# Kernel optimization log

Measured on AMD Instinct MI355X. Metric: run time of the kernel, lower is better.

The kernel has to match this reference:

```python
import jax, jax.numpy as jnp
from jax import lax

D_MODEL = 1024
BATCH = 4
SEQ = 4096
DEPTH = 2
DEC_BATCH = 128
DEC_SEQ = 1
PAST_LEN = 8192

N_MIXERS = 2
HEAD_DIM = 64
RWKV_HEADS = D_MODEL // HEAD_DIM
DECAY_LORA = 64
AAA_LORA = 64
GATE_LORA = 128
N_MIX_VEC = 6
ATT_HEADS = D_MODEL // HEAD_DIM
KV_HEADS = 4
GROUP = ATT_HEADS // KV_HEADS
WINDOW = 128
ATT_BLOCK = 128
ROPE_DIM = HEAD_DIM // 4
ROPE_THETA = 500000.0
D_FF = 4 * D_MODEL
N_RWKV = (DEPTH + N_MIXERS - 1) // N_MIXERS
N_ATTN = DEPTH // N_MIXERS
NORM_EPS = 1e-6
LNX_EPS = 64e-5
N_ADA = 6


def rms_norm(x, g):
    xf = x.astype(jnp.float32)
    y = xf * lax.rsqrt(jnp.mean(xf * xf, axis=-1, keepdims=True) + NORM_EPS)
    return (y * g.astype(jnp.float32)).astype(x.dtype)


def ada_params(c, w, b):
    m = jax.nn.silu(c) @ w + b
    m = m.reshape(c.shape[0], N_ADA, 1, D_MODEL)
    return [m[:, i] for i in range(N_ADA)]


def pre_norm(x, g, shift, scale):
    return rms_norm(x, g) * (1 + scale) + shift


def rope_partial(x, pos):
    half = ROPE_DIM // 2
    inv_freq = ROPE_THETA ** (-jnp.arange(half, dtype=jnp.float32) / half)
    ang = pos.astype(jnp.float32)[:, None] * inv_freq[None, :]
    cos = jnp.cos(ang)[:, None, :]
    sin = jnp.sin(ang)[:, None, :]
    xf = x[..., :ROPE_DIM].astype(jnp.float32)
    x1, x2 = xf[..., :half], xf[..., half:]
    rot = jnp.concatenate([x1 * cos - x2 * sin, x2 * cos + x1 * sin], axis=-1).astype(x.dtype)
    return jnp.concatenate([rot, x[..., ROPE_DIM:]], axis=-1)


def sink_softmax(scores, sink):
    s = sink[:, :, None, None]
    m = jnp.maximum(jnp.max(scores, axis=-1, keepdims=True), s)
    p = jnp.exp(scores - m)
    return p / (jnp.sum(p, axis=-1, keepdims=True) + jnp.exp(s - m))


def sq_relu_mlp(h, w_up, w_down):
    return jnp.square(jax.nn.relu(h @ w_up)) @ w_down


def wkv7_step(state, inp):
    r_t, w_t, k_t, v_t, a_t, b_t = inp
    sa = jnp.einsum('bhij,bhj->bhi', state, a_t)
    state = (state * w_t[:, :, None, :] + sa[..., None] * b_t[:, :, None, :]
             + v_t[..., None] * k_t[:, :, None, :])
    y = jnp.einsum('bhij,bhj->bhi', state, r_t)
    return state, y


def rwkv7_time_mix(h, shift_prev, wkv_prev, mix, w_r, w_k, w_v, w_o, w0, w1, w2,
                   a0, a1, a2, g1, g2, k_k, k_a, r_k, lnx_g, lnx_b):
    B, S, D = h.shape
    H, N = RWKV_HEADS, HEAD_DIM
    f32 = jnp.float32
    prev = jnp.concatenate([shift_prev[:, None, :].astype(h.dtype), h[:, :-1]], axis=1)
    xx = prev - h
    xr, xw, xk, xv, xa, xg = [h + xx * mix[i] for i in range(N_MIX_VEC)]
    r = xr @ w_r
    k = xk @ w_k
    v = xv @ w_v
    w = -jax.nn.softplus(-(w0 + jnp.tanh(xw @ w1) @ w2)) - 0.5
    a = jax.nn.sigmoid(a0 + (xa @ a1) @ a2)
    g = jax.nn.sigmoid(xg @ g1) @ g2
    heads = lambda t: t.reshape(B, S, H, N).astype(f32)
    kk = heads(k * k_k)
    kk = kk / jnp.maximum(jnp.sqrt(jnp.sum(kk * kk, axis=-1, keepdims=True)), 1e-12)
    k = k * (1 + (a - 1) * k_a)
    r_h, k_h, v_h, a_h = heads(r), heads(k), heads(v), heads(a)
    decay = jnp.exp(-jnp.exp(heads(w)))
    seq_first = lambda t: jnp.moveaxis(t, 1, 0)
    xs = tuple(seq_first(t) for t in (r_h, decay, k_h, v_h, -kk, kk * a_h))
    state, y = lax.scan(wkv7_step, wkv_prev.astype(f32), xs)
    y = jnp.moveaxis(y, 0, 1)
    mu = jnp.mean(y, axis=-1, keepdims=True)
    var = jnp.mean(jnp.square(y - mu), axis=-1, keepdims=True)
    y = ((y - mu) * lax.rsqrt(var + LNX_EPS) * lnx_g.astype(f32).reshape(H, N)
         + lnx_b.astype(f32).reshape(H, N))
    bonus = jnp.sum(r_h * k_h * r_k.astype(f32), axis=-1, keepdims=True) * v_h
    out = ((y + bonus).reshape(B, S, D).astype(h.dtype) * g) @ w_o
    return out, h[:, -1], state.astype(wkv_prev.dtype)


def qkv_proj(h, w_qkv, b_qkv, pos):
    B, S, _ = h.shape
    qkv = h @ w_qkv + b_qkv
    nq, nk = ATT_HEADS * HEAD_DIM, KV_HEADS * HEAD_DIM
    q = qkv[..., :nq].reshape(B, S, ATT_HEADS, HEAD_DIM)
    k = qkv[..., nq:nq + nk].reshape(B, S, KV_HEADS, HEAD_DIM)
    v = qkv[..., nq + nk:].reshape(B, S, KV_HEADS, HEAD_DIM)
    return rope_partial(q, pos), rope_partial(k, pos), v


def swa_prompt(h, w_qkv, b_qkv, w_o, sink):
    B, S, _ = h.shape
    pos = jnp.arange(S, dtype=jnp.int32)
    q, k, v = qkv_proj(h, w_qkv, b_qkv, pos)
    nb = S // ATT_BLOCK
    qb = q.reshape(B, nb, ATT_BLOCK, KV_HEADS, GROUP, HEAD_DIM)
    kb = k.reshape(B, nb, ATT_BLOCK, KV_HEADS, HEAD_DIM)
    vb = v.reshape(B, nb, ATT_BLOCK, KV_HEADS, HEAD_DIM)

    def with_prev(t):
        prev = jnp.concatenate([jnp.zeros_like(t[:, :1]), t[:, :-1]], axis=1)
        return jnp.concatenate([prev, t], axis=2)

    kw, vw = with_prev(kb), with_prev(vb)
    scores = jnp.einsum('bnqkgd,bnskd->bnkgqs', qb, kw,
                        preferred_element_type=jnp.float32) * (HEAD_DIM ** -0.5)
    blk = jnp.arange(nb, dtype=jnp.int32)[:, None, None]
    qpos = blk * ATT_BLOCK + jnp.arange(ATT_BLOCK, dtype=jnp.int32)[None, :, None]
    kpos = (blk - 1) * ATT_BLOCK + jnp.arange(2 * ATT_BLOCK, dtype=jnp.int32)[None, None, :]
    mask = (kpos <= qpos) & (kpos >= qpos - WINDOW) & (kpos >= 0)
    scores = jnp.where(mask[None, :, None, None], scores, -jnp.inf)
    probs = sink_softmax(scores, sink.astype(jnp.float32).reshape(KV_HEADS, GROUP)).astype(h.dtype)
    o = jnp.einsum('bnkgqs,bnskd->bnqkgd', probs, vw).reshape(B, S, ATT_HEADS * HEAD_DIM)
    w_keep = min(WINDOW, S)
    return o @ w_o, k[:, S - w_keep:], v[:, S - w_keep:]


def swa_sample(h, k_buf, v_buf, w_qkv, b_qkv, w_o, sink):
    B, S, _ = h.shape
    W = k_buf.shape[1]
    qpos = PAST_LEN + jnp.arange(S, dtype=jnp.int32)
    q, k, v = qkv_proj(h, w_qkv, b_qkv, qpos)
    k_all = jnp.concatenate([k_buf.astype(k.dtype), k], axis=1)
    v_all = jnp.concatenate([v_buf.astype(v.dtype), v], axis=1)
    kpos = jnp.concatenate([PAST_LEN - W + jnp.arange(W, dtype=jnp.int32), qpos])
    mask = (kpos[None, :] <= qpos[:, None]) & (kpos[None, :] >= qpos[:, None] - WINDOW)
    qg = q.reshape(B, S, KV_HEADS, GROUP, HEAD_DIM)
    scores = jnp.einsum('bqkgd,bskd->bkgqs', qg, k_all,
                        preferred_element_type=jnp.float32) * (HEAD_DIM ** -0.5)
    scores = jnp.where(mask, scores, -jnp.inf)
    probs = sink_softmax(scores, sink.astype(jnp.float32).reshape(KV_HEADS, GROUP)).astype(h.dtype)
    o = jnp.einsum('bkgqs,bskd->bqkgd', probs, v_all).reshape(B, S, ATT_HEADS * HEAD_DIM)
    return o @ w_o, k_all[:, S:], v_all[:, S:]


def setup_inputs(seed: int = 0) -> dict:
    key = jax.random.key(seed)
    ks = iter(jax.random.split(key, 64))
    f32 = jnp.float32

    def nrm(shape, scale):
        return jax.random.normal(next(ks), shape, f32) * scale

    def uni(shape, lo, hi):
        return jax.random.uniform(next(ks), shape, f32, lo, hi)

    D, H, N = D_MODEL, RWKV_HEADS, HEAD_DIM
    w_buf = min(WINDOW, PAST_LEN)
    qkv_out = (ATT_HEADS + 2 * KV_HEADS) * HEAD_DIM
    return {
        'x_prompt': nrm((BATCH, SEQ, D), 1.0),
        'x_sample': nrm((DEC_BATCH, DEC_SEQ, D), 1.0),
        'c_prompt': nrm((BATCH, D), 1.0),
        'c_sample': nrm((DEC_BATCH, D), 1.0),
        'state_wkv': nrm((N_RWKV, DEC_BATCH, H, N, N), 0.3),
        'state_shift': nrm((N_RWKV, DEC_BATCH, D), 1.0),
        'cache_k': nrm((N_ATTN, DEC_BATCH, w_buf, KV_HEADS, HEAD_DIM), 1.0),
        'cache_v': nrm((N_ATTN, DEC_BATCH, w_buf, KV_HEADS, HEAD_DIM), 1.0),
        'norm1_g': 1.0 + nrm((DEPTH, D), 0.05),
        'norm2_g': 1.0 + nrm((DEPTH, D), 0.05),
        'ada_w': nrm((DEPTH, D, N_ADA * D), 0.5 * D ** -0.5),
        'ada_b': nrm((DEPTH, N_ADA * D), 0.02),
        'mlp_up': nrm((DEPTH, D, D_FF), D ** -0.5),
        'mlp_down': nrm((DEPTH, D_FF, D), D_FF ** -0.5),
        'final_g': 1.0 + nrm((D,), 0.05),
        'rw_mix': uni((N_RWKV, N_MIX_VEC, D), 0.0, 1.0),
        'rw_wr': nrm((N_RWKV, D, D), D ** -0.5),
        'rw_wk': nrm((N_RWKV, D, D), D ** -0.5),
        'rw_wv': nrm((N_RWKV, D, D), D ** -0.5),
        'rw_wo': nrm((N_RWKV, D, D), D ** -0.5),
        'rw_w0': uni((N_RWKV, D), -6.0, 1.0),
        'rw_w1': nrm((N_RWKV, D, DECAY_LORA), D ** -0.5),
        'rw_w2': nrm((N_RWKV, DECAY_LORA, D), 0.5 * DECAY_LORA ** -0.5),
        'rw_a0': nrm((N_RWKV, D), 0.5),
        'rw_a1': nrm((N_RWKV, D, AAA_LORA), D ** -0.5),
        'rw_a2': nrm((N_RWKV, AAA_LORA, D), 0.5 * AAA_LORA ** -0.5),
        'rw_g1': nrm((N_RWKV, D, GATE_LORA), D ** -0.5),
        'rw_g2': nrm((N_RWKV, GATE_LORA, D), GATE_LORA ** -0.5),
        'rw_kk': 0.85 + nrm((N_RWKV, D), 0.05),
        'rw_ka': 1.0 + nrm((N_RWKV, D), 0.05),
        'rw_rk': nrm((N_RWKV, H, N), 0.1),
        'rw_lnx_g': 1.0 + nrm((N_RWKV, D), 0.05),
        'rw_lnx_b': nrm((N_RWKV, D), 0.02),
        'at_wqkv': nrm((N_ATTN, D, qkv_out), D ** -0.5),
        'at_bqkv': nrm((N_ATTN, qkv_out), 0.02),
        'at_wo': nrm((N_ATTN, ATT_HEADS * HEAD_DIM, D), (ATT_HEADS * HEAD_DIM) ** -0.5),
        'at_sink': nrm((N_ATTN, ATT_HEADS), 1.0),
    }


def reference(x_prompt, x_sample, c_prompt, c_sample, state_wkv, state_shift, cache_k, cache_v,
              norm1_g, norm2_g, ada_w, ada_b, mlp_up, mlp_down, final_g,
              rw_mix, rw_wr, rw_wk, rw_wv, rw_wo, rw_w0, rw_w1, rw_w2, rw_a0, rw_a1, rw_a2,
              rw_g1, rw_g2, rw_kk, rw_ka, rw_rk, rw_lnx_g, rw_lnx_b,
              at_wqkv, at_bqkv, at_wo, at_sink):
    xp, xs = x_prompt, x_sample
    bp = xp.shape[0]
    wkv_p, wkv_s, sh_p, sh_s = [], [], [], []
    k_p, k_s, v_p, v_s = [], [], [], []
    for i in range(DEPTH):
        mp = ada_params(c_prompt, ada_w[i], ada_b[i])
        ms = ada_params(c_sample, ada_w[i], ada_b[i])
        hp = pre_norm(xp, norm1_g[i], mp[0], mp[1])
        hs = pre_norm(xs, norm1_g[i], ms[0], ms[1])
        j = i // N_MIXERS
        if i % N_MIXERS == 0:
            prm = (rw_mix[j], rw_wr[j], rw_wk[j], rw_wv[j], rw_wo[j], rw_w0[j], rw_w1[j], rw_w2[j],
                   rw_a0[j], rw_a1[j], rw_a2[j], rw_g1[j], rw_g2[j], rw_kk[j], rw_ka[j], rw_rk[j],
                   rw_lnx_g[j], rw_lnx_b[j])
            zero_shift = jnp.zeros((bp, D_MODEL), hp.dtype)
            zero_wkv = jnp.zeros((bp, RWKV_HEADS, HEAD_DIM, HEAD_DIM), hp.dtype)
            op, shift_new_p, wkv_new_p = rwkv7_time_mix(hp, zero_shift, zero_wkv, *prm)
            os_, shift_new_s, wkv_new_s = rwkv7_time_mix(hs, state_shift[j], state_wkv[j], *prm)
            sh_p.append(shift_new_p)
# ... rest of the reference not shown
```

## Files before the change

kernel.hip:

```cpp
#include <hip/hip_runtime.h>
#include <hip/hip_cooperative_groups.h>
#include <cstdio>
namespace cg = cooperative_groups;

typedef unsigned short u16;
typedef __attribute__((ext_vector_type(8))) short bf16x8;
typedef __attribute__((ext_vector_type(4))) float f32x4;

constexpr int NP = 16384, MROWS = 16512, MPAD = 16640;
constexpr int NTHR = 512;
constexpr size_t MEG = 1048576;
constexpr int LDH = 1088, LDU = 4160;

constexpr size_t O_Y = 0, O_WKVP = 16908288, O_WKVS = 17170432, O_SHP = 25559040, O_SHS = 25563136,
                 O_KP = 25694208, O_KS = 25825280, O_VP = 30019584, O_VS = 30150656;

constexpr size_t WT_WR = 0, WT_WK = WT_WR + 1024 * LDH, WT_WV = WT_WK + 1024 * LDH, WT_WO = WT_WV + 1024 * LDH,
                 WT_W1 = WT_WO + 1024 * LDH, WT_A1 = WT_W1 + 64 * LDH, WT_G1 = WT_A1 + 64 * LDH, WT_W2 = WT_G1 + 128 * LDH,
                 WT_A2 = WT_W2 + 65536, WT_G2 = WT_A2 + 65536, WT_UP0 = WT_G2 + 131072, WT_DN0 = WT_UP0 + 4096 * LDH,
                 WT_QKV = WT_DN0 + 1024 * LDU, WT_WO1 = WT_QKV + 1536 * LDH, WT_UP1 = WT_WO1 + 1024 * LDH,
                 WT_DN1 = WT_UP1 + 4096 * LDH, WT_END = WT_DN1 + 1024 * LDU;
constexpr size_t WS_WT = 0;
constexpr size_t WS_H = WS_WT + WT_END * 2;
constexpr size_t WS_ZR = WS_H + (size_t)MPAD * LDH * 2;
// ... 397 lines not shown
      tl[(e >> 6) * 65 + (e & 63)] = v[i];
    }
    const int tnx = t + G;
    if (tnx < nt) ldtile(tnx);
    __syncthreads();
    const int n = tid >> 3, kc = tid & 7;
    float f[8];
#pragma unroll
    for (int j = 0; j < 8; ++j) f[j] = tl[(kc * 8 + j) * 65 + n];
    uint4 o;
    o.x = pack2(f[0], f[1]);
    o.y = pack2(f[2], f[3]);
    o.z = pack2(f[4], f[5]);
    o.w = pack2(f[6], f[7]);
    *(uint4*)(dst + (size_t)(n0 + n) * ldk + k0 + kc * 8) = o;
    __syncthreads();
    t = tnx;
  }
}

__device__ __forceinline__ void phase0(const Params& p, char* lds) {
  float* tl = (float*)lds;
  u16* wt = (u16*)(p.ws + WS_WT);
  u16* adawt = (u16*)(p.ws + S_ADAWT);
  int rot = 0;
#define CJ(SRC, DST, K, N)            \
  conv_job(SRC, DST, K, N, ((K) == 1024 ? LDH : (K) == 4096 ? LDU : (K)), tl, rot);  \
  rot += ((K) >> 6) * ((N) >> 6);
  CJ(p.ada_w, adawt, 1024, 6144)
  CJ(p.ada_w + (size_t)1024 * 6144, adawt + (size_t)6144 * LDH, 1024, 6144)
  CJ(p.rw_wr, wt + WT_WR, 1024, 1024)
  CJ(p.rw_wk, wt + WT_WK, 1024, 1024)
  CJ(p.rw_wv, wt + WT_WV, 1024, 1024)
  CJ(p.rw_wo, wt + WT_WO, 1024, 1024)
  CJ(p.rw_w1, wt + WT_W1, 1024, 64)
  CJ(p.rw_a1, wt + WT_A1, 1024, 64)
  CJ(p.rw_g1, wt + WT_G1, 1024, 128)
  CJ(p.rw_w2, wt + WT_W2, 64, 1024)
  CJ(p.rw_a2, wt + WT_A2, 64, 1024)
  CJ(p.rw_g2, wt + WT_G2, 128, 1024)
  CJ(p.mlp_up, wt + WT_UP0, 1024, 4096)
  CJ(p.mlp_down, wt + WT_DN0, 4096, 1024)
  CJ(p.at_wqkv, wt + WT_QKV, 1024, 1536)
  CJ(p.at_wo, wt + WT_WO1, 1024, 1024)
  CJ(p.mlp_up + (size_t)4 * MEG, wt + WT_UP1, 1024, 4096)
  CJ(p.mlp_down + (size_t)4 * MEG, wt + WT_DN1, 4096, 1024)
#undef CJ
  const int gtid = blockIdx.x * NTHR + threadIdx.x, gsz = gridDim.x * NTHR;
  u16* siluc = (u16*)(p.ws + S_SILUC);
  for (int i = gtid; i < 256 * 1024; i += gsz) {
    int row = i >> 10, col = i & 1023;
    float c = 0.f;
    if (row < 4) c = p.c_prompt[row * 1024 + col];
    else if (row < 132) c = p.c_sample[(row - 4) * 1024 + col];
    siluc[i] = f2bf(c * sigmoidf_(c));
  }
  u16* hs = (u16*)(p.ws + WS_HS);
  for (int i = gtid; i < 128 * 1024; i += gsz) hs[(size_t)(i >> 10) * LDH + (i & 1023)] = f2bf(p.state_shift[i]);
  u16* zr = (u16*)(p.ws + WS_ZR);
  for (int i = gtid; i < LDH; i += gsz) zr[i] = 0;
  float2* tab = (float2*)(p.ws + WS_TAB);
  for (int i = gtid; i < 4097 * 8; i += gsz) {
    int pi = i >> 3, f = i & 7;
    float pos = pi < 4096 ? (float)pi : 8192.f;
    float inv = f == 0 ? 1.0f : f == 1 ? 0.1939227432012558f : f == 2 ? 0.03760603070259094f : f == 3 ? 0.007292664609849453f
              : f == 4 ? 0.0014142135623842478f : f == 5 ? 0.00027424818836152554f : f == 6 ? 5.318296098266728e-05f
              : 1.0313386155758053e-05f;
    float ang = pos * inv;
    double t = (double)ang * 0.15915494309189535;
    t -= rint(t);
    float fr = (float)t;
    tab[i] = make_float2(__builtin_amdgcn_cosf(fr), __builtin_amdgcn_sinf(fr));
  }
}

__device__ __forceinline__ void phase_ada(const Params& p, char* lds) {
  const u16* siluc = (const u16*)(p.ws + S_SILUC);
  const u16* adawt = (const u16*)(p.ws + S_ADAWT);
  float* mod = (float*)(p.ws + WS_MOD);
  for (int t = blockIdx.x; t < 96; t += gridDim.x) {
    const int layer = t / 48, nt = t % 48;
    const int m0 = 0, n0 = nt * 128;
    const float* bias = p.ada_b + layer * 6144;
    float* mo = mod + (size_t)layer * 132 * 6144;
    gemm_tile<false>(siluc, 1024, nullptr, adawt + (size_t)layer * 6144 * LDH, LDH, 6144, 1024, m0, n0, lds, [&](EPI_ARGS) {
      EPI_FOREACH(acc, if (row < 132) {
        const float4 b4 = *(const float4*)(bias + col0);
        *(float4*)(mo + (size_t)row * 6144 + col0) = make_float4(v[0] + b4.x, v[1] + b4.y, v[2] + b4.z, v[3] + b4.w);
      })
    });
  }
}

__device__ __forceinline__ void phase_norm(const Params& p, int layer, int which, bool from_input, bool shift_out) {
  const int lane = threadIdx.x & 63, w = threadIdx.x >> 6;
  const float* mod = (const float*)(p.ws + WS_MOD);
  u16* H = (u16*)(p.ws + WS_H);
  const float* g = (which ? p.norm2_g : p.norm1_g) + layer * 1024;
  const int nw = gridDim.x * 8;
  auto xrow = [&](int row) {
    return from_input ? (row < NP ? p.x_prompt + (size_t)row * 1024 : p.x_sample + (size_t)(row - NP) * 1024)
                      : (const float*)p.out + (size_t)row * 1024;
  };
  float4 gg[4];
#pragma unroll
  for (int i = 0; i < 4; ++i) gg[i] = *(const float4*)(g + lane * 4 + 256 * i);
  int row = blockIdx.x * 8 + w;
  float4 xn[4];
  if (row < MROWS) {
    const float* xr = xrow(row);
#pragma unroll
    for (int i = 0; i < 4; ++i) xn[i] = *(const float4*)(xr + lane * 4 + 256 * i);
  }
  while (row < MROWS) {
    float4 x[4];
#pragma unroll
    for (int i = 0; i < 4; ++i) x[i] = xn[i];
    const int nrow = row + nw;
    if (nrow < MROWS) {
      const float* xr = xrow(nrow);
#pragma unroll
      for (int i = 0; i < 4; ++i) xn[i] = *(const float4*)(xr + lane * 4 + 256 * i);
    }
    const int bi = bidx_of(row);
    const float* mb = mod + ((size_t)layer * 132 + bi) * 6144;
    const float* sh = mb + (which ? 3 : 0) * 1024;
    const float* sc = mb + (which ? 4 : 1) * 1024;
    float4 s4[4], c4[4];
#pragma unroll
    for (int i = 0; i < 4; ++i) {
      s4[i] = *(const float4*)(sh + lane * 4 + 256 * i);
      c4[i] = *(const float4*)(sc + lane * 4 + 256 * i);
    }
    float ss = 0.f;
#pragma unroll
    for (int i = 0; i < 4; ++i) ss += x[i].x * x[i].x + x[i].y * x[i].y + x[i].z * x[i].z + x[i].w * x[i].w;
    ss = wavesum(ss);
    const float rs = rsqrtf(ss * (1.f / 1024.f) + 1e-6f);
    const bool so = shift_out && (row >= NP || (row & 4095) == 4095);
    float* sop = row >= NP ? p.out + O_SHS + (size_t)(row - NP) * 1024 : p.out + O_SHP + (size_t)(row >> 12) * 1024;
#pragma unroll
    for (int i = 0; i < 4; ++i) {
      const int c = lane * 4 + 256 * i;
      float4 h;
      h.x = x[i].x * rs * gg[i].x * (1.f + c4[i].x) + s4[i].x;
      h.y = x[i].y * rs * gg[i].y * (1.f + c4[i].y) + s4[i].y;
      h.z = x[i].z * rs * gg[i].z * (1.f + c4[i].z) + s4[i].z;
      h.w = x[i].w * rs * gg[i].w * (1.f + c4[i].w) + s4[i].w;
      uint2 pk;
      pk.x = pack2(h.x, h.y);
      pk.y = pack2(h.z, h.w);
      *(uint2*)(H + (size_t)row * LDH + c) = pk;
      if (so) *(float4*)(sop + c) = h;
      if (from_input && row >= NP) *(float4*)(p.out + (size_t)row * 1024 + c) = x[i];
    }
    row = nrow;
  }
}

__device__ __forceinline__ void phase_final(const Params& p) {
  const int lane = threadIdx.x & 63, w = threadIdx.x >> 6;
  const int nw = gridDim.x * 8;
  for (int row = blockIdx.x * 8 + w; row < MROWS; row += nw) {
    float* xr = p.out + (size_t)row * 1024;
    float4 x[4];
    float ss = 0.f;
#pragma unroll
    for (int i = 0; i < 4; ++i) {
      x[i] = *(const float4*)(xr + lane * 4 + 256 * i);
      ss += x[i].x * x[i].x + x[i].y * x[i].y + x[i].z * x[i].z + x[i].w * x[i].w;
    }
    ss = wavesum(ss);
    const float rs = rsqrtf(ss * (1.f / 1024.f) + 1e-6f);
#pragma unroll
    for (int i = 0; i < 4; ++i) {
      const int c = lane * 4 + 256 * i;
      float4 gg = *(const float4*)(p.final_g + c);
      float4 h;
      h.x = x[i].x * rs * gg.x;
      h.y = x[i].y * rs * gg.y;
      h.z = x[i].z * rs * gg.z;
      h.w = x[i].w * rs * gg.w;
      *(float4*)(xr + c) = h;
    }
  }
}

__device__ __forceinline__ void phase_rwkv_proj(const Params& p, char* lds) {
  const u16* H = (const u16*)(p.ws + WS_H);
  const u16* wt = (const u16*)(p.ws + WS_WT);
  u16* R = (u16*)(p.ws + S_R);
  u16* Kk = (u16*)(p.ws + S_K);
  u16* V = (u16*)(p.ws + S_V);
  u16* WH = (u16*)(p.ws + S_WH);
  u16* AH = (u16*)(p.ws + S_AH);
  u16* GH = (u16*)(p.ws + S_GH);
  for (int t = blockIdx.x; t < 65 * 27; t += gridDim.x) {
    const int mt = t / 27, j = t % 27;
    const int m0 = mt * 256;
    int kind, n0, N, mixi;
    const u16* Bt;
    if (j < 8) { kind = 0; n0 = j * 128; N = 1024; mixi = 0; Bt = wt + WT_WR; }
    else if (j < 16) { kind = 1; n0 = (j - 8) * 128; N = 1024; mixi = 2; Bt = wt + WT_WK; }
    else if (j < 24) { kind = 2; n0 = (j - 16) * 128; N = 1024; mixi = 3; Bt = wt + WT_WV; }
    else if (j == 24) { kind = 3; n0 = 0; N = 64; mixi = 1; Bt = wt + WT_W1; }
    else if (j == 25) { kind = 4; n0 = 0; N = 64; mixi = 4; Bt = wt + WT_A1; }
    else { kind = 5; n0 = 0; N = 128; mixi = 5; Bt = wt + WT_G1; }
    gemm_tile<true>(H, LDH, p.rw_mix + mixi * 1024, Bt, LDH, N, 1024, m0, n0, lds, [&](EPI_ARGS) {
      u16* dst = kind == 0 ? R : kind == 1 ? Kk : kind == 2 ? V : kind == 3 ? WH : kind == 4 ? AH : GH;
      const int ld = kind < 3 ? 1024 : (kind == 5 ? 128 : 64);
      EPI_FOREACH(acc, if (row < MROWS && col0 < ld) {
        f32x4 o = v;
        if (kind == 3) {
          _Pragma("unroll") for (int q = 0; q < 4; ++q) o[q] = 1.f - 2.f / (__expf(2.f * v[q]) + 1.f);
        } else if (kind == 5) {
          _Pragma("unroll") for (int q = 0; q < 4; ++q) o[q] = sigmoidf_(v[q]);
        }
        *(uint2*)(dst + (size_t)row * ld + col0) = pack4(o);
      })
    });
  }
}

__device__ __forceinline__ void phase_rwkv_lora2(const Params& p, char* lds) {
  const u16* wt = (const u16*)(p.ws + WS_WT);
  const u16* WH = (const u16*)(p.ws + S_WH);
  const u16* AH = (const u16*)(p.ws + S_AH);
  u16* EW = (u16*)(p.ws + S_EW);
  u16* Aa = (u16*)(p.ws + S_A);
  for (int t = blockIdx.x; t < 65 * 8; t += gridDim.x) {
    const int mt = t >> 3, j = t & 7;
    const int m0 = mt * 256, n0 = (j & 3) * 256;
    const bool isw = j < 4;
    gemm_tile256(isw ? WH : AH, 64, wt + (isw ? WT_W2 : WT_A2), 64, 64, m0, n0, lds, mt == 64, [&](EPI_ARGS) {
      const float* b0 = isw ? p.rw_w0 : p.rw_a0;
      EPI_FOREACH(acc, if (row < MROWS) {
        const float4 b4 = *(const float4*)(b0 + col0);
        const float s0 = sigmoidf_(v[0] + b4.x), s1 = sigmoidf_(v[1] + b4.y), s2 = sigmoidf_(v[2] + b4.z), s3 = sigmoidf_(v[3] + b4.w);
        if (isw) {
          const float c = 0.6065306597126334f;
          uint2 o;
          o.x = (unsigned)f2h(c * s0) | ((unsigned)f2h(c * s1) << 16);
          o.y = (unsigned)f2h(c * s2) | ((unsigned)f2h(c * s3) << 16);
          *(uint2*)(EW + (size_t)row * 1024 + col0) = o;
        } else {
          uint2 o;
          o.x = pack2(s0, s1);
          o.y = pack2(s2, s3);
          *(uint2*)(Aa + (size_t)row * 1024 + col0) = o;
        }
      })
    });
  }
}

constexpr int PAIR_TS = 624;
constexpr int PAIR_BUF = 8 * PAIR_TS;

__device__ __forceinline__ void phase_scan(const Params& p, char* lds) {
  const int tid = threadIdx.x, lane = tid & 63, w = tid >> 6;
  const u16* R = (const u16*)(p.ws + S_R);
  const u16* Kk = (const u16*)(p.ws + S_K);
  const u16* V = (const u16*)(p.ws + S_V);
  const u16* EW = (const u16*)(p.ws + S_EW);
  const u16* Aa = (const u16*)(p.ws + S_A);
  u16* Y = (u16*)(p.ws + WS_H);
  float* RK = (float*)(p.ws + WS_RK);
  float* ring = (float*)lds;
  float* ybuf = (float*)(lds + 2 * PAIR_BUF * 4);
  for (int item = blockIdx.x; item < 256; item += gridDim.x) {
    const int chain = item >> 2, qr = item & 3, b = chain >> 4, h = chain & 15;
    const size_t rowbase = (size_t)b * 4096;
    __syncthreads();
    if (tid >= 256) {
      const int pt = tid - 256, grp = pt >> 7, pair = (pt & 127) >> 4, cq = pt & 15;
      const int ch = h * 64 + cq * 4;
      const float4 kk4 = *(const float4*)(p.rw_kk + ch), ka4 = *(const float4*)(p.rw_ka + ch), rk4 = *(const float4*)(p.rw_rk + ch);
      struct PS {
        uint2 rr[2], rk_[2], rv[2], ra_[2], re[2];
      };
      PS S0, S1;
      auto pload = [&](PS& S, int c) __attribute__((always_inline)) {
#pragma unroll
        for (int q = 0; q < 2; ++q) {
          const size_t off = (rowbase + (size_t)c * 16 + pair * 2 + q) * 1024 + ch;
          S.rr[q] = *(const uint2*)(R + off);
          S.rk_[q] = *(const uint2*)(Kk + off);
          S.rv[q] = *(const uint2*)(V + off);
          S.ra_[q] = *(const uint2*)(Aa + off);
          S.re[q] = *(const uint2*)(EW + off);
        }
      };
      auto pproc = [&](PS& S, int c) __attribute__((always_inline)) {
        const float kkw[4] = {kk4.x, kk4.y, kk4.z, kk4.w}, kaw[4] = {ka4.x, ka4.y, ka4.z, ka4.w}, rkw[4] = {rk4.x, rk4.y, rk4.z, rk4.w};
        float am[2][4], dc[2][4], bm[2][4], kp[2][4], rf[2][4], vf[2][4];
#pragma unroll
        for (int q = 0; q < 2; ++q) {
          const uint2 rr = S.rr[q], rk_ = S.rk_[q], rv = S.rv[q], ra_ = S.ra_[q], re = S.re[q];
          const float rfx[4] = {bflo(rr.x), bfhi(rr.x), bflo(rr.y), bfhi(rr.y)};
          const float kf[4] = {bflo(rk_.x), bfhi(rk_.x), bflo(rk_.y), bfhi(rk_.y)};
          const float vfx[4] = {bflo(rv.x), bfhi(rv.x), bflo(rv.y), bfhi(rv.y)};
          const float af[4] = {bflo(ra_.x), bfhi(ra_.x), bflo(ra_.y), bfhi(ra_.y)};
          const float ef[4] = {h2f((u16)(re.x & 0xffff)), h2f((u16)(re.x >> 16)), h2f((u16)(re.y & 0xffff)), h2f((u16)(re.y >> 16))};
          float kkr[4], ss = 0.f, rks = 0.f;
#pragma unroll
          for (int j = 0; j < 4; ++j) {
            kkr[j] = kf[j] * kkw[j];
            ss += kkr[j] * kkr[j];
            kp[q][j] = kf[j] * (1.f + (af[j] - 1.f) * kaw[j]);
            rks += rfx[j] * kp[q][j] * rkw[j];
            rf[q][j] = rfx[j];
            vf[q][j] = vfx[j];
          }
          ss = rowsum16(ss);
          rks = rowsum16(rks);
          const float inv = 1.f / fmaxf(sqrtf(ss), 1e-12f);
#pragma unroll
          for (int j = 0; j < 4; ++j) {
            am[q][j] = -kkr[j] * inv;
            dc[q][j] = __expf(-ef[j]);
            bm[q][j] = kkr[j] * inv * af[j];
          }
          if (cq == 0 && qr == 0) RK[(rowbase + (size_t)c * 16 + pair * 2 + q) * 16 + h] = rks;
        }
        float aw[4], w12[4], b1w[4], k1w[4], wr1[4], wr2[4];
        float cba = 0.f, cka = 0.f, br1 = 0.f, kr1 = 0.f, br12 = 0.f, kr12 = 0.f, br2 = 0.f, kr2 = 0.f;
#pragma unroll
        for (int j = 0; j < 4; ++j) {
          aw[j] = dc[0][j] * am[1][j];
          w12[j] = dc[0][j] * dc[1][j];
          b1w[j] = bm[0][j] * dc[1][j];
          k1w[j] = kp[0][j] * dc[1][j];
          wr1[j] = dc[0][j] * rf[0][j];
          wr2[j] = w12[j] * rf[1][j];
          cba += bm[0][j] * am[1][j];
          cka += kp[0][j] * am[1][j];
          br1 += bm[0][j] * rf[0][j];
          kr1 += kp[0][j] * rf[0][j];
          br12 += b1w[j] * rf[1][j];
          kr12 += k1w[j] * rf[1][j];
          br2 += bm[1][j] * rf[1][j];
          kr2 += kp[1][j] * rf[1][j];
        }
        cba = rowsum16(cba);
        cka = rowsum16(cka);
        br1 = rowsum16(br1);
        kr1 = rowsum16(kr1);
        br12 = rowsum16(br12);
        kr12 = rowsum16(kr12);
        br2 = rowsum16(br2);
        kr2 = rowsum16(kr2);
        float* slot = ring + (c & 1) * PAIR_BUF + pair * PAIR_TS;
        *(float4*)(slot + cq * 4) = make_float4(am[0][0], am[0][1], am[0][2], am[0][3]);
        *(float4*)(slot + 64 + cq * 4) = make_float4(aw[0], aw[1], aw[2], aw[3]);
        *(float4*)(slot + 128 + cq * 4) = make_float4(w12[0], w12[1], w12[2], w12[3]);
        *(float4*)(slot + 192 + cq * 4) = make_float4(b1w[0], b1w[1], b1w[2], b1w[3]);
        *(float4*)(slot + 256 + cq * 4) = make_float4(k1w[0], k1w[1], k1w[2], k1w[3]);
        *(float4*)(slot + 320 + cq * 4) = make_float4(bm[1][0], bm[1][1], bm[1][2], bm[1][3]);
        *(float4*)(slot + 384 + cq * 4) = make_float4(kp[1][0], kp[1][1], kp[1][2], kp[1][3]);
        *(float4*)(slot + 448 + cq * 4) = make_float4(wr1[0], wr1[1], wr1[2], wr1[3]);
        *(float4*)(slot + 512 + cq * 4) = make_float4(wr2[0], wr2[1], wr2[2], wr2[3]);
        if ((cq >> 2) == qr) {
          *(float4*)(slot + 576 + (cq & 3) * 4) = make_float4(vf[0][0], vf[0][1], vf[0][2], vf[0][3]);
          *(float4*)(slot + 592 + (cq & 3) * 4) = make_float4(vf[1][0], vf[1][1], vf[1][2], vf[1][3]);
        }
        if (cq == 0) {
          *(float4*)(slot + 608) = make_float4(cba, cka, br1, kr1);
          *(float4*)(slot + 612) = make_float4(br12, kr12, br2, kr2);
        }
      };
      if (grp == 0) {
        pload(S0, 0);
        pproc(S0, 0);
        pload(S1, 2);
        pload(S0, 4);
      } else {
        pload(S0, 1);
// ... 372 lines not shown
      const int q0 = hf * 64 + i * 16;
      const bf16x8 qf0 = qfa[i][0];
      const bf16x8 qf1 = qfa[i][1];
      f32x4 s[9];
#pragma unroll
      for (int j = 0; j < 9; ++j) {
        const char* kp = Ks + (q0 + j * 16 + lr) * 144 + lg * 16;
        const bf16x8 k0 = *(const bf16x8*)kp;
        const bf16x8 k1 = *(const bf16x8*)(kp + 64);
        f32x4 z = {0.f, 0.f, 0.f, 0.f};
        z = __builtin_amdgcn_mfma_f32_16x16x32_bf16(qf0, k0, z, 0, 0, 0);
        z = __builtin_amdgcn_mfma_f32_16x16x32_bf16(qf1, k1, z, 0, 0, 0);
        s[j] = z;
      }
      float mx[4], sum[4];
#pragma unroll
      for (int r = 0; r < 4; ++r) {
        const int ql = lg * 4 + r;
        float m = sink;
#pragma unroll
        for (int j = 0; j < 9; ++j) {
          float v = s[j][r] * 0.125f;
          bool ok = true;
          if (j == 0) ok = (lr >= ql);
          if (j == 8) ok = (lr <= ql);
          if (n == 0 && (q0 + j * 16 + lr) < 128) ok = false;
          v = ok ? v : -INFINITY;
          s[j][r] = v;
          m = fmaxf(m, v);
        }
        mx[r] = rowmax16(m);
      }
#pragma unroll
      for (int r = 0; r < 4; ++r) {
        float sm = 0.f;
#pragma unroll
        for (int j = 0; j < 9; ++j) {
          const float e = __expf(s[j][r] - mx[r]);
          s[j][r] = e;
          sm += e;
        }
        sm = rowsum16(sm);
        sum[r] = sm + __expf(sink - mx[r]);
      }
      u16* P = (u16*)Ps;
#pragma unroll
      for (int j = 0; j < 9; ++j)
#pragma unroll
        for (int r = 0; r < 4; ++r) P[(lg * 4 + r) * 168 + j * 16 + lr] = f2bf(s[j][r]);
      __builtin_amdgcn_wave_barrier();
      f32x4 o[4];
#pragma unroll
      for (int nd = 0; nd < 4; ++nd) o[nd] = f32x4{0.f, 0.f, 0.f, 0.f};
#pragma unroll
      for (int kk = 0; kk < 5; ++kk) {
        const bf16x8 pf = *(const bf16x8*)(Ps + lr * 336 + kk * 64 + lg * 16);
#pragma unroll
        for (int nd = 0; nd < 4; ++nd) {
          const bf16x8 vf = *(const bf16x8*)(Vs + (nd * 16 + lr) * 560 + (q0 + kk * 32 + lg * 8) * 2);
          o[nd] = __builtin_amdgcn_mfma_f32_16x16x32_bf16(pf, vf, o[nd], 0, 0, 0);
        }
      }
#pragma unroll
      for (int nd = 0; nd < 4; ++nd)
#pragma unroll
        for (int r = 0; r < 4; ++r) {
          const float v = o[nd][r] / sum[r];
          O[((size_t)b * 4096 + n * 128 + q0 + lg * 4 + r) * LDH + qh * 64 + nd * 16 + lr] = f2bf(v);
        }
      __builtin_amdgcn_wave_barrier();
    }
  }
  float* qs = (float*)lds;
  float* sc = (float*)(lds + 1024);
  float* part = (float*)(lds + 1024 + 2112);
  for (int it = blockIdx.x; it < 512; it += gridDim.x) {
    const int b = it >> 2, kvh = it & 3;
    const size_t row = (size_t)NP + b;
    __syncthreads();
    if (tid < 256) qs[tid] = bf2f(Qb[row * 1024 + kvh * 256 + tid]);
    __syncthreads();
    {
      const int key = tid >> 2, g = tid & 3;
      const float* kp = p.cache_k + (((size_t)b * 128 + key) * 4 + kvh) * 64;
      float dot = 0.f;
#pragma unroll
      for (int d4 = 0; d4 < 16; ++d4) {
        const float4 kv = *(const float4*)(kp + d4 * 4);
        const float* q = qs + g * 64 + d4 * 4;
        dot += kv.x * q[0] + kv.y * q[1] + kv.z * q[2] + kv.w * q[3];
      }
      sc[g * 132 + key] = dot * 0.125f;
      if (key >= 1) {
        float* dst = p.out + O_KS + (((size_t)b * 128 + key - 1) * 4 + kvh) * 64 + g * 16;
        const float* src = kp + g * 16;
#pragma unroll
        for (int d4 = 0; d4 < 4; ++d4) *(float4*)(dst + d4 * 4) = *(const float4*)(src + d4 * 4);
      }
      if (tid < 4) {
        const float* kn = p.out + O_KS + (((size_t)b * 128 + 127) * 4 + kvh) * 64;
        float d2 = 0.f;
        for (int d = 0; d < 64; ++d) d2 += kn[d] * qs[tid * 64 + d];
        sc[tid * 132 + 128] = d2 * 0.125f;
      }
    }
    __syncthreads();
    if (w < 4) {
      const float sink = p.at_sink[kvh * 4 + w];
      float* s = sc + w * 132;
      const float v0 = s[lane], v1 = s[64 + lane], v2 = lane == 0 ? s[128] : -INFINITY;
      float m = fmaxf(fmaxf(v0, v1), fmaxf(v2, sink));
      m = wavemax(m);
      const float e0 = __expf(v0 - m), e1 = __expf(v1 - m), e2 = lane == 0 ? __expf(v2 - m) : 0.f;
      float sm = wavesum(e0 + e1 + e2) + __expf(sink - m);
      const float inv = 1.f / sm;
      s[lane] = e0 * inv;
      s[64 + lane] = e1 * inv;
      if (lane == 0) s[128] = e2 * inv;
    }
    __syncthreads();
    {
      const int d = tid & 63, g = (tid >> 6) & 3, half = tid >> 8;
      const float* vp = p.cache_v + (((size_t)b * 128) * 4 + kvh) * 64 + d;
      float accv = 0.f;
      for (int key = half * 64; key < half * 64 + 64; ++key) {
        const float vv = vp[(size_t)key * 256];
        accv += sc[g * 132 + key] * vv;
        if (g == 0 && key >= 1) p.out[O_VS + (((size_t)b * 128 + key - 1) * 4 + kvh) * 64 + d] = vv;
      }
      if (half == 1) accv += sc[g * 132 + 128] * p.out[O_VS + (((size_t)b * 128 + 127) * 4 + kvh) * 64 + d];
      part[(half * 4 + g) * 64 + d] = accv;
    }
    __syncthreads();
    if (tid < 256) {
      const int d = tid & 63, g = tid >> 6;
      O[row * LDH + (kvh * 4 + g) * 64 + d] = f2bf(part[g * 64 + d] + part[(4 + g) * 64 + d]);
    }
  }
}

__global__ void __launch_bounds__(NTHR) mega(Params p) {
  extern __shared__ __attribute__((aligned(16))) char lds[];
  cg::grid_group grid = cg::this_grid();
  volatile LAS unsigned* xst = (volatile LAS unsigned*)(lds + LDS_BYTES);
  if (threadIdx.x == 0) { xst[0] = 0u; xst[1] = 0u; }
  __syncthreads();
  const XcdBarrier xb = xcd_barrier_post((unsigned*)(p.ws + WS_BAR), xst);
  const u16* wt = (const u16*)(p.ws + WS_WT);
  phase0(p, lds);
  if (p.out == nullptr) grid.sync();
  xcd_barrier(xb);
  phase_ada(p, lds);
  xcd_barrier(xb);
  phase_norm(p, 0, 0, true, true);
  xcd_barrier(xb);
  phase_rwkv_proj(p, lds);
  xcd_barrier(xb);
  phase_rwkv_lora2(p, lds);
  xcd_barrier(xb);
  phase_scan(p, lds);
  xcd_barrier(xb);
  phase_gate(p, lds);
  xcd_barrier(xb);
  phase_oproj(p, lds, (const u16*)(p.ws + WS_H), 1024, wt + WT_WO, 0, 2, true);
  xcd_barrier(xb);
  phase_norm(p, 0, 1, false, false);
  xcd_barrier(xb);
  phase_up(p, lds, wt + WT_UP0);
  xcd_barrier(xb);
  phase_oproj(p, lds, (const u16*)(p.ws + S_UP), 4096, wt + WT_DN0, 0, 5, false);
  xcd_barrier(xb);
  phase_norm(p, 1, 0, false, false);
  xcd_barrier(xb);
  phase_qkv(p, lds);
  xcd_barrier(xb);
  phase_attn(p, lds);
  xcd_barrier(xb);
  phase_oproj(p, lds, (const u16*)(p.ws + S_O), 1024, wt + WT_WO1, 1, 2, false);
  xcd_barrier(xb);
  phase_norm(p, 1, 1, false, false);
  xcd_barrier(xb);
  phase_up(p, lds, wt + WT_UP1);
  xcd_barrier(xb);
  phase_oproj(p, lds, (const u16*)(p.ws + S_UP), 4096, wt + WT_DN1, 1, 5, false);
  xcd_barrier(xb);
  phase_final(p);
}

extern "C" void kernel_launch(void* const* d_in, const int* in_sizes, int n_in, void* d_out, int out_size, void* d_ws,
                              size_t ws_size, hipStream_t stream) {
  static int grid_blocks = 0;
  if (grid_blocks == 0) {
    if (ws_size < WS_END) {
      fprintf(stderr, "kernel_launch: workspace too small: %zu < %zu\n", ws_size, (size_t)WS_END);
      grid_blocks = -1;
      return;
    }
    int dev = 0, cus = 0, per_cu = 0;
    hipGetDevice(&dev);
    hipDeviceGetAttribute(&cus, hipDeviceAttributeMultiprocessorCount, dev);
    hipFuncSetAttribute((const void*)mega, hipFuncAttributeMaxDynamicSharedMemorySize, LDS_BYTES + 16);
    hipOccupancyMaxActiveBlocksPerMultiprocessor(&per_cu, (const void*)mega, NTHR, LDS_BYTES + 16);
    if (per_cu < 1) per_cu = 1;
    grid_blocks = cus * per_cu;
  }
  if (grid_blocks < 0) return;
  Params p{};
  const float** pp = (const float**)&p;
  for (int i = 0; i < 37; ++i) pp[i] = (const float*)d_in[i];
  p.out = (float*)d_out;
  p.ws = (char*)d_ws;
  hipMemsetAsync((char*)d_ws + WS_BAR, 0, 16384, stream);
  void* args[] = {&p};
  hipError_t e = hipLaunchCooperativeKernel((const void*)mega, dim3(grid_blocks), dim3(NTHR), args, LDS_BYTES + 16, stream);
  if (e != hipSuccess) fprintf(stderr, "cooperative launch failed: %s (grid %d)\n", hipGetErrorString(e), grid_blocks);
}
```

Measured before the change: 2.240 ms.

## Precompute token-shift mixed RWKV inputs in norm phase, use 256-wide GEMM tiles

```diff
diff --git a/kernel.hip b/kernel.hip
--- a/kernel.hip
+++ b/kernel.hip
@@ -573,9 +573,91 @@
       pk.y = pack2(h.z, h.w);
       *(uint2*)(H + (size_t)row * LDH + c) = pk;
       if (so) *(float4*)(sop + c) = h;
-      if (from_input && row >= NP) *(float4*)(p.out + (size_t)row * 1024 + c) = x[i];
     }
     row = nrow;
+  }
+}
+
+__device__ __forceinline__ void phase_norm_mix(const Params& p) {
+  const int lane = threadIdx.x & 63, w = threadIdx.x >> 6;
+  const float* mod = (const float*)(p.ws + WS_MOD);
+  u16* H = (u16*)(p.ws + WS_H);
+  u16* XR = (u16*)p.out;
+  u16* XK = XR + (size_t)MROWS * 1024;
+  u16* XV = (u16*)(p.ws + S_EW);
+  const float* g = p.norm1_g;
+  const int nw = gridDim.x * 8;
+  f32x4 gg[4], mr[4], mk[4], mv[4];
+#pragma unroll
+  for (int i = 0; i < 4; ++i) {
+    const int c = lane * 4 + 256 * i;
+    gg[i] = *(const f32x4*)(g + c);
+    mr[i] = *(const f32x4*)(p.rw_mix + c);
+    mk[i] = *(const f32x4*)(p.rw_mix + 2 * 1024 + c);
+    mv[i] = *(const f32x4*)(p.rw_mix + 3 * 1024 + c);
+  }
+  auto xrow = [&](int row) { return row < NP ? p.x_prompt + (size_t)row * 1024 : p.x_sample + (size_t)(row - NP) * 1024; };
+  auto hrow = [&](const f32x4 (&x)[4], int row, f32x4 (&h)[4]) __attribute__((always_inline)) {
+    float ss = 0.f;
+#pragma unroll
+    for (int i = 0; i < 4; ++i) ss += x[i][0] * x[i][0] + x[i][1] * x[i][1] + x[i][2] * x[i][2] + x[i][3] * x[i][3];
+    ss = wavesum(ss);
+    const float rs = rsqrtf(ss * (1.f / 1024.f) + 1e-6f);
+    const float* mb = mod + (size_t)bidx_of(row) * 6144;
+#pragma unroll
+    for (int i = 0; i < 4; ++i) {
+      const int c = lane * 4 + 256 * i;
+      const f32x4 s4 = *(const f32x4*)(mb + c), c4 = *(const f32x4*)(mb + 1024 + c);
+      h[i] = x[i] * rs * gg[i] * (1.f + c4) + s4;
+    }
+  };
+  for (int chunk = blockIdx.x * 8 + w; chunk < MROWS / 8; chunk += nw) {
+    const int r0 = chunk * 8;
+    f32x4 hp[4], x[4], xn[4];
+    if (r0 < NP && (r0 & 4095) != 0) {
+      const float* xr = xrow(r0 - 1);
+#pragma unroll
+      for (int i = 0; i < 4; ++i) x[i] = *(const f32x4*)(xr + lane * 4 + 256 * i);
+      hrow(x, r0 - 1, hp);
+    } else {
+#pragma unroll
+      for (int i = 0; i < 4; ++i) hp[i] = f32x4{0.f, 0.f, 0.f, 0.f};
+    }
+    {
+      const float* xr = xrow(r0);
+#pragma unroll
+      for (int i = 0; i < 4; ++i) xn[i] = *(const f32x4*)(xr + lane * 4 + 256 * i);
+    }
+#pragma unroll 1
+    for (int rr = 0; rr < 8; ++rr) {
+      const int row = r0 + rr;
+#pragma unroll
+      for (int i = 0; i < 4; ++i) x[i] = xn[i];
+      if (rr + 1 < 8) {
+        const float* xr = xrow(row + 1);
+#pragma unroll
+        for (int i = 0; i < 4; ++i) xn[i] = *(const f32x4*)(xr + lane * 4 + 256 * i);
+      }
+      if (row >= NP) {
+#pragma unroll
+        for (int i = 0; i < 4; ++i) hp[i] = *(const f32x4*)(p.state_shift + (size_t)(row - NP) * 1024 + lane * 4 + 256 * i);
+      }
+      f32x4 h[4];
+      hrow(x, row, h);
+      const bool so = row >= NP || (row & 4095) == 4095;
+      float* sop = row >= NP ? p.out + O_SHS + (size_t)(row - NP) * 1024 : p.out + O_SHP + (size_t)(row >> 12) * 1024;
+#pragma unroll
+      for (int i = 0; i < 4; ++i) {
+        const int c = lane * 4 + 256 * i;
+        *(uint2*)(H + (size_t)row * LDH + c) = pack4(h[i]);
+        if (so) *(f32x4*)(sop + c) = h[i];
+        const f32x4 dd = hp[i] - h[i];
+        *(uint2*)(XR + (size_t)row * 1024 + c) = pack4(h[i] + dd * mr[i]);
+        *(uint2*)(XK + (size_t)row * 1024 + c) = pack4(h[i] + dd * mk[i]);
+        *(uint2*)(XV + (size_t)row * 1024 + c) = pack4(h[i] + dd * mv[i]);
+        hp[i] = h[i];
+      }
+    }
   }
 }
 
@@ -610,40 +692,54 @@
 __device__ __forceinline__ void phase_rwkv_proj(const Params& p, char* lds) {
   const u16* H = (const u16*)(p.ws + WS_H);
   const u16* wt = (const u16*)(p.ws + WS_WT);
+  const u16* XR = (const u16*)p.out;
+  const u16* XK = XR + (size_t)MROWS * 1024;
+  const u16* XV = (const u16*)(p.ws + S_EW);
   u16* R = (u16*)(p.ws + S_R);
   u16* Kk = (u16*)(p.ws + S_K);
   u16* V = (u16*)(p.ws + S_V);
   u16* WH = (u16*)(p.ws + S_WH);
   u16* AH = (u16*)(p.ws + S_AH);
   u16* GH = (u16*)(p.ws + S_GH);
-  for (int t = blockIdx.x; t < 65 * 27; t += gridDim.x) {
-    const int mt = t / 27, j = t % 27;
-    const int m0 = mt * 256;
-    int kind, n0, N, mixi;
-    const u16* Bt;
-    if (j < 8) { kind = 0; n0 = j * 128; N = 1024; mixi = 0; Bt = wt + WT_WR; }
-    else if (j < 16) { kind = 1; n0 = (j - 8) * 128; N = 1024; mixi = 2; Bt = wt + WT_WK; }
-    else if (j < 24) { kind = 2; n0 = (j - 16) * 128; N = 1024; mixi = 3; Bt = wt + WT_WV; }
-    else if (j == 24) { kind = 3; n0 = 0; N = 64; mixi = 1; Bt = wt + WT_W1; }
-    else if (j == 25) { kind = 4; n0 = 0; N = 64; mixi = 4; Bt = wt + WT_A1; }
-    else { kind = 5; n0 = 0; N = 128; mixi = 5; Bt = wt + WT_G1; }
-    gemm_tile<true>(H, LDH, p.rw_mix + mixi * 1024, Bt, LDH, N, 1024, m0, n0, lds, [&](EPI_ARGS) {
-      u16* dst = kind == 0 ? R : kind == 1 ? Kk : kind == 2 ? V : kind == 3 ? WH : kind == 4 ? AH : GH;
-      const int ld = kind < 3 ? 1024 : (kind == 5 ? 128 : 64);
-      EPI_FOREACH(acc, if (row < MROWS && col0 < ld) {
-        f32x4 o = v;
-        if (kind == 3) {
-          _Pragma("unroll") for (int q = 0; q < 4; ++q) o[q] = 1.f - 2.f / (__expf(2.f * v[q]) + 1.f);
-        } else if (kind == 5) {
-          _Pragma("unroll") for (int q = 0; q < 4; ++q) o[q] = sigmoidf_(v[q]);
-        }
-        *(uint2*)(dst + (size_t)row * ld + col0) = pack4(o);
-      })
-    });
+  for (int u = blockIdx.x; u < 780 + 195; u += gridDim.x) {
+    if (u < 780) {
+      const int kind = u / 260, t = u - kind * 260;
+      const int mt = t >> 2, nt = t & 3;
+      const int m0 = mt * 256, n0 = nt * 256;
+      const u16* A = kind == 2 ? XV : XR + (size_t)kind * ((size_t)MROWS * 1024);
+      const u16* Bt = wt + WT_WR + (size_t)kind * (1024 * LDH);
+      u16* dst = R + (size_t)kind * (RSZ / 2);
+      gemm_tile256(A, 1024, Bt, LDH, 1024, m0, n0, lds, mt == 64, [&](EPI_ARGS) {
+        EPI_FOREACH(acc, if (row < MROWS) *(uint2*)(dst + (size_t)row * 1024 + col0) = pack4(v);)
+      });
+    } else {
+      const int s_ = u - 780;
+      const int mt = s_ / 3, kind = 3 + (s_ - mt * 3);
+      const int m0 = mt * 256, n0 = 0;
+      const int N = kind == 5 ? 128 : 64, mixi = kind == 3 ? 1 : kind;
+      const u16* Bt = wt + WT_W1 + (size_t)(kind - 3) * (64 * LDH);
+      gemm_tile<true>(H, LDH, p.rw_mix + mixi * 1024, Bt, LDH, N, 1024, m0, n0, lds, [&](EPI_ARGS) {
+        u16* dst = WH + (size_t)(kind - 3) * ((size_t)MPAD * 64);
+        const int ld = kind == 5 ? 128 : 64;
+        EPI_FOREACH(acc, if (row < MROWS && col0 < ld) {
+          f32x4 o = v;
+          if (kind == 3) {
+            _Pragma("unroll") for (int q = 0; q < 4; ++q) o[q] = 1.f - 2.f / (__expf(2.f * v[q]) + 1.f);
+          } else if (kind == 5) {
+            _Pragma("unroll") for (int q = 0; q < 4; ++q) o[q] = sigmoidf_(v[q]);
+          }
+          *(uint2*)(dst + (size_t)row * ld + col0) = pack4(o);
+        })
+      });
+    }
   }
 }
 
 __device__ __forceinline__ void phase_rwkv_lora2(const Params& p, char* lds) {
+  {
+    const int gtid = blockIdx.x * NTHR + threadIdx.x, gsz = gridDim.x * NTHR;
+    for (int i = gtid; i < 128 * 256; i += gsz) ((float4*)(p.out + (size_t)NP * 1024))[i] = ((const float4*)p.x_sample)[i];
+  }
   const u16* wt = (const u16*)(p.ws + WS_WT);
   const u16* WH = (const u16*)(p.ws + S_WH);
   const u16* AH = (const u16*)(p.ws + S_AH);
@@ -1322,7 +1418,7 @@
   xcd_barrier(xb);
   phase_ada(p, lds);
   xcd_barrier(xb);
-  phase_norm(p, 0, 0, true, true);
+  phase_norm_mix(p);
   xcd_barrier(xb);
   phase_rwkv_proj(p, lds);
   xcd_barrier(xb);
```

Result: no change. 2.205 ms (-1.6%).
